# Optimization experiments

Hardware: AMD Instinct MI355X
Metric: run time of the kernel (lower is better)

Reference implementation:

```python
"""One inference step of a hybrid decoder trunk (DEPTH layers) serving two request groups with the same weights.

Layer (pre-RMSNorm, plain residual adds):
  x = x + 1/2 * SwiGLU_1(RMSNorm(x))                      # macaron half-step FFN before mixing
  h = RMSNorm(x); z = h @ w_in                            # ONE combined input projection
  z -> [q (8x64) | k (2x64) | v (2x64) | u (512) | gv (512)] # columns partitioned among head groups
  head group A: sliding-window (128) GQA with rotary + learned per-head sinks, banded 128-query blocks
  head group B: chunked gMLP spatial gating, chunks of 128: gelu(u) * (tril(W_s) @ RMSNorm(gelu(gv)) + b)
  x = x + w_out @ concat(RMSNorm(A), RMSNorm(B))           # ONE output projection
  x = x + 1/2 * SwiGLU_2(RMSNorm(x))                      # macaron half-step FFN after mixing
Final RMSNorm after the stack.

Inputs:
  x_prompt    (BATCH, SEQ, D_MODEL)            positions 0..SEQ-1
  x_sample    (DEC_BATCH, DEC_SEQ, D_MODEL)    positions PAST_LEN..PAST_LEN+DEC_SEQ-1
  cache_k_win (DEPTH, DEC_BATCH, min(WINDOW,PAST_LEN), N_KV, HEAD_DIM)  rotated keys of the last window positions
  cache_v_win (DEPTH, DEC_BATCH, min(WINDOW,PAST_LEN), N_KV, HEAD_DIM)
  weights (leading DEPTH axis except norm_final)
Outputs (tuple):
  y_prompt          (BATCH, SEQ, D_MODEL)
  y_sample          (DEC_BATCH, DEC_SEQ, D_MODEL)
  new_k_win_prompt  (DEPTH, BATCH, min(WINDOW,SEQ), N_KV, HEAD_DIM)
  new_v_win_prompt  (DEPTH, BATCH, min(WINDOW,SEQ), N_KV, HEAD_DIM)
  new_k_win_sample  (DEPTH, DEC_BATCH, min(WINDOW,PAST_LEN), N_KV, HEAD_DIM)
  new_v_win_sample  (DEPTH, DEC_BATCH, min(WINDOW,PAST_LEN), N_KV, HEAD_DIM)
  new_gv_prompt     (DEPTH, BATCH, CHUNK, G_HEADS, G_DIM)   gMLP v rows of the prompt's last chunk
  new_gv_sample     (DEPTH, DEC_BATCH, DEC_SEQ, G_HEADS, G_DIM)  gMLP v rows of the new chunk opened at PAST_LEN
"""
import jax, jax.numpy as jnp
from jax import lax

D_MODEL = 1024
BATCH = 4
SEQ = 4096
DEPTH = 1
DEC_BATCH = 128
DEC_SEQ = 4
PAST_LEN = 16384

D_MIX = D_MODEL
D_ATTN = D_MIX // 2
D_GMLP = D_MIX - D_ATTN
HEAD_DIM = 64
N_HEADS = D_ATTN // HEAD_DIM
N_KV = 2
GQA = N_HEADS // N_KV
WINDOW = 128
ROPE_THETA = 10000.0
CHUNK = 128
G_DIM = 64
G_HEADS = D_GMLP // G_DIM
D_FF = 2816
EPS = 1e-6
Q_W = N_HEADS * HEAD_DIM
KV_W = N_KV * HEAD_DIM
D_IN = Q_W + 2 * KV_W + 2 * D_GMLP


def _rmsnorm(x, g):
    xf = x.astype(jnp.float32)
    y = xf * lax.rsqrt(jnp.mean(xf * xf, axis=-1, keepdims=True) + EPS)
    return (y * g.astype(jnp.float32)).astype(x.dtype)


def _rope(x, pos):
    inv_freq = ROPE_THETA ** (-jnp.arange(0, HEAD_DIM, 2, dtype=jnp.float32) / HEAD_DIM)
    ang = pos.astype(jnp.float32)[:, None] * inv_freq[None, :]
    c = jnp.cos(ang)[:, None, :]
    s = jnp.sin(ang)[:, None, :]
    xf = x.astype(jnp.float32)
    x1, x2 = xf[..., :HEAD_DIM // 2], xf[..., HEAD_DIM // 2:]
    return jnp.concatenate([x1 * c - x2 * s, x2 * c + x1 * s], axis=-1).astype(x.dtype)


def _ffn_half(x, g, wg, wu, wd):
    h = _rmsnorm(x, g)
    return x + 0.5 * ((jax.nn.silu(h @ wg) * (h @ wu)) @ wd)


def _in_proj(h, w_in, g_v):
    z = h @ w_in
    lead = z.shape[:-1]
    i1 = Q_W
    i2 = i1 + KV_W
    i3 = i2 + KV_W
    i4 = i3 + D_GMLP
    q = z[..., :i1].reshape(*lead, N_HEADS, HEAD_DIM)
    k = z[..., i1:i2].reshape(*lead, N_KV, HEAD_DIM)
    v = z[..., i2:i3].reshape(*lead, N_KV, HEAD_DIM)
    u = jax.nn.gelu(z[..., i3:i4])
    gv = _rmsnorm(jax.nn.gelu(z[..., i4:]), g_v).reshape(*lead, G_HEADS, G_DIM)
    return q, k, v, u, gv


def _sink_attend(q, k, v, valid, sinks):
    s = jnp.einsum('...qkgd,...skd->...kgqs', q, k).astype(jnp.float32) * (HEAD_DIM ** -0.5)
    s = jnp.where(valid, s, -jnp.inf)
    sink = jnp.broadcast_to(sinks.astype(jnp.float32).reshape(N_KV, GQA, 1, 1), s.shape[:-1] + (1,))
    p = jax.nn.softmax(jnp.concatenate([s, sink], axis=-1), axis=-1)[..., :-1]
    return jnp.einsum('...kgqs,...skd->...qkgd', p.astype(v.dtype), v)


def _swa_prompt(q, k, v, sinks):
    B, S = q.shape[:2]
    nb = S // WINDOW
    qb = q.reshape(B, nb, WINDOW, N_KV, GQA, HEAD_DIM)
    kp = jnp.pad(k, ((0, 0), (WINDOW, 0), (0, 0), (0, 0)))
    vp = jnp.pad(v, ((0, 0), (WINDOW, 0), (0, 0), (0, 0)))
    kb = jnp.concatenate([kp[:, :S].reshape(B, nb, WINDOW, N_KV, HEAD_DIM),
                          k.reshape(B, nb, WINDOW, N_KV, HEAD_DIM)], axis=2)
    vb = jnp.concatenate([vp[:, :S].reshape(B, nb, WINDOW, N_KV, HEAD_DIM),
                          v.reshape(B, nb, WINDOW, N_KV, HEAD_DIM)], axis=2)
    qi = jnp.arange(WINDOW)
    sj = jnp.arange(2 * WINDOW)
    n = jnp.arange(nb)
    dist = WINDOW + qi[:, None] - sj[None, :]
    kpos = (n[:, None] - 1) * WINDOW + sj[None, :]
    valid = ((dist >= 0) & (dist < WINDOW))[None] & (kpos >= 0)[:, None, :]
    o = _sink_attend(qb, kb, vb, valid[None, :, None, None], sinks)
    return o.reshape(B, S, Q_W)


def _swa_sample(q, k_all, v_all, kpos, qpos, sinks):
    Bd, T = q.shape[:2]
    qg = q.reshape(Bd, T, N_KV, GQA, HEAD_DIM)
    dist = qpos[:, None] - kpos[None, :]
    valid = (dist >= 0) & (dist < WINDOW)
    o = _sink_attend(qg, k_all, v_all, valid, sinks)
    return o.reshape(Bd, T, Q_W)


def _gmlp(u, gv, ws, b_s):
    B, L = u.shape[:2]
    c = min(L, CHUNK)
    vb = gv.reshape(B, L // c, c, G_HEADS, G_DIM)
    mixed = jnp.einsum('hts,bnshd->bnthd', ws[:, :c, :c], vb) + b_s[:, :c].T[None, None, :, :, None]
    return u * mixed.reshape(B, L, D_GMLP)


def _out_proj(ya, yg, g_a, g_g, w_out):
    return jnp.concatenate([_rmsnorm(ya, g_a), _rmsnorm(yg, g_g)], axis=-1) @ w_out


def setup_inputs(seed: int = 0) -> dict:
    key = jax.random.key(seed)
    ks = jax.random.split(key, 24)
    f32 = jnp.float32
    w_buf = min(WINDOW, PAST_LEN)

    def nrm(k, shape, scale):
        return jax.random.normal(k, shape, f32) * scale

    def gain(k, shape):
        return 1.0 + 0.02 * jax.random.normal(k, shape, f32)

    return {
        "x_prompt": nrm(ks[0], (BATCH, SEQ, D_MODEL), 1.0),
        "x_sample": nrm(ks[1], (DEC_BATCH, DEC_SEQ, D_MODEL), 1.0),
        "cache_k_win": nrm(ks[2], (DEPTH, DEC_BATCH, w_buf, N_KV, HEAD_DIM), 1.0),
        "cache_v_win": nrm(ks[3], (DEPTH, DEC_BATCH, w_buf, N_KV, HEAD_DIM), 1.0),
        "norm_ffn1": gain(ks[4], (DEPTH, D_MODEL)),
        "ffn1_gate": nrm(ks[5], (DEPTH, D_MODEL, D_FF), D_MODEL ** -0.5),
        "ffn1_up": nrm(ks[6], (DEPTH, D_MODEL, D_FF), D_MODEL ** -0.5),
        "ffn1_down": nrm(ks[7], (DEPTH, D_FF, D_MODEL), D_FF ** -0.5),
        "norm_mix": gain(ks[8], (DEPTH, D_MODEL)),
        "w_in": nrm(ks[9], (DEPTH, D_MODEL, D_IN), D_MODEL ** -0.5),
        "attn_sinks": nrm(ks[10], (DEPTH, N_HEADS), 0.5),
        "gmlp_v_norm": gain(ks[11], (DEPTH, D_GMLP)),
        "gmlp_w_s": nrm(ks[12], (DEPTH, G_HEADS, CHUNK, CHUNK), CHUNK ** -0.5),
        "gmlp_b_s": gain(ks[13], (DEPTH, G_HEADS, CHUNK)),
        "norm_attn_out": gain(ks[14], (DEPTH, D_ATTN)),
        "norm_gmlp_out": gain(ks[15], (DEPTH, D_GMLP)),
        "w_out": nrm(ks[16], (DEPTH, D_MIX, D_MODEL), D_MIX ** -0.5),
        "norm_ffn2": gain(ks[17], (DEPTH, D_MODEL)),
        "ffn2_gate": nrm(ks[18], (DEPTH, D_MODEL, D_FF), D_MODEL ** -0.5),
        "ffn2_up": nrm(ks[19], (DEPTH, D_MODEL, D_FF), D_MODEL ** -0.5),
        "ffn2_down": nrm(ks[20], (DEPTH, D_FF, D_MODEL), D_FF ** -0.5),
        "norm_final": gain(ks[21], (D_MODEL,)),
    }


def reference(x_prompt, x_sample, cache_k_win, cache_v_win, norm_ffn1, ffn1_gate, ffn1_up, ffn1_down,
              norm_mix, w_in, attn_sinks, gmlp_v_norm, gmlp_w_s, gmlp_b_s, norm_attn_out, norm_gmlp_out,
              w_out, norm_ffn2, ffn2_gate, ffn2_up, ffn2_down, norm_final):
    S = x_prompt.shape[1]
    T = x_sample.shape[1]
    w_buf = cache_k_win.shape[2]
    pos_p = jnp.arange(S, dtype=jnp.int32)
    pos_s = PAST_LEN + jnp.arange(T, dtype=jnp.int32)
    kpos_s = jnp.concatenate([PAST_LEN - w_buf + jnp.arange(w_buf, dtype=jnp.int32), pos_s])
    tril = jnp.tril(jnp.ones((CHUNK, CHUNK), dtype=bool))

    hp, hs = x_prompt, x_sample
    kwp, vwp, kws, vws, gvp, gvs = [], [], [], [], [], []
    for l in range(DEPTH):
        hp = _ffn_half(hp, norm_ffn1[l], ffn1_gate[l], ffn1_up[l], ffn1_down[l])
        hs = _ffn_half(hs, norm_ffn1[l], ffn1_gate[l], ffn1_up[l], ffn1_down[l])
        ws = jnp.where(tril, gmlp_w_s[l], jnp.zeros((), gmlp_w_s.dtype))

        q, k, v, u, gv = _in_proj(_rmsnorm(hp, norm_mix[l]), w_in[l], gmlp_v_norm[l])
        q = _rope(q, pos_p)
        k = _rope(k, pos_p)
        ya = _swa_prompt(q, k, v, attn_sinks[l])
        yg = _gmlp(u, gv, ws, gmlp_b_s[l])
        hp = hp + _out_proj(ya, yg, norm_attn_out[l], norm_gmlp_out[l], w_out[l])
        kwp.append(k[:, -min(WINDOW, S):])
        vwp.append(v[:, -min(WINDOW, S):])
        gvp.append(gv[:, -CHUNK:])

        q, k, v, u, gv = _in_proj(_rmsnorm(hs, norm_mix[l]), w_in[l], gmlp_v_norm[l])
        q = _rope(q, pos_s)
        k = _rope(k, pos_s)
        k_all = jnp.concatenate([cache_k_win[l].astype(k.dtype), k], axis=1)
        v_all = jnp.concatenate([cache_v_win[l].astype(v.dtype), v], axis=1)
        ya = _swa_sample(q, k_all, v_all, kpos_s, pos_s, attn_sinks[l])
        yg = _gmlp(u, gv, ws, gmlp_b_s[l])
        hs = hs + _out_proj(ya, yg, norm_attn_out[l], norm_gmlp_out[l], w_out[l])
        kws.append(k_all[:, -w_buf:])
        vws.append(v_all[:, -w_buf:])
        gvs.append(gv)

        hp = _ffn_half(hp, norm_ffn2[l], ffn2_gate[l], ffn2_up[l], ffn2_down[l])
        hs = _ffn_half(hs, norm_ffn2[l], ffn2_gate[l], ffn2_up[l], ffn2_down[l])

    y_prompt = _rmsnorm(hp, norm_final)
    y_sample = _rmsnorm(hs, norm_final)
    return (y_prompt, y_sample, jnp.stack(kwp), jnp.stack(vwp), jnp.stack(kws), jnp.stack(vws),
            jnp.stack(gvp), jnp.stack(gvs))
```

## Files before the change

kernel.hip:

```cpp
#include <hip/hip_runtime.h>
#include <cstdio>
#include <cstdint>
#include <cmath>
namespace pg8 {
#define PG8_LAS __attribute__((address_space(3)))
typedef unsigned short bf16_t;
typedef short bf16x8 __attribute__((ext_vector_type(8)));
typedef float f32x4 __attribute__((ext_vector_type(4)));
typedef unsigned u32x4 __attribute__((ext_vector_type(4)));
constexpr int BM = 256, BK = 64, HALF = 128, HTB = HALF * BK * 2  , STAGE_BYTES = 8 * HTB, NXCD = 8, WGM = 8;

__host__ __device__ __forceinline__ int lds_byte(int r, int c) { const int st = (r >> 4) * 2 + (c >> 5), rr = r & 15, cc = c & 31, ob = rr * 64 + cc * 2; return st * 1024 + (ob ^ (((ob >> 9) & 1) << 5)); }
__host__ __device__ __forceinline__ void stage_rc(int b, int& R, int& C) { const int st = b / 1024, sb = b % 1024, swz = sb ^ (((sb >> 9) & 1) << 5); R = (st >> 1) * 16 + swz / 64; C = (st & 1) * 32 + (swz % 64) / 2; }
__host__ __device__ __forceinline__ int perm32(int rho) { const int n = rho >> 4, i = rho & 15; return 8 * (i >> 2) + 4 * n + (i & 3); }

struct Unit { int pm, pn; };
struct Gemm { const bf16_t* A; const bf16_t* Bt; int M, N, K; };

struct StaticOrder {
    int nM, nN, nwg, G, c;
    __host__ __device__ void init(int M, int N, int G_, int c_) { nM = M / BM; nN = N / BM; nwg = nM * nN; G = G_; c = c_; }
    __host__ __device__ bool next(int i, Unit& u) const {
        const long L = (long)i * G + c; if (L >= nwg) return false;
        int wgid = (int)L; { const int q = nwg / NXCD, r = nwg % NXCD, xcd = wgid % NXCD, off = wgid / NXCD; wgid = (xcd < r ? xcd * (q + 1) : r * (q + 1) + (xcd - r) * q) + off; }
        const int nig = WGM * nN, gid = wgid / nig, fm = gid * WGM, gsz = (nM - fm) < WGM ? (nM - fm) : WGM;
        u.pm = fm + ((wgid % nig) % gsz); u.pn = (wgid % nig) / gsz; return true;
    }
    __device__ __forceinline__ void a_ready(const Unit&) const {}
    __device__ __forceinline__ void done(const Unit&) const {}
};

__device__ __forceinline__ unsigned cvt_pk_bf16(float lo, float hi) { unsigned r; asm volatile("v_cvt_pk_bf16_f32 %0, %1, %2" : "=v"(r) : "v"(lo), "v"(hi)); return r; }
typedef float f32x2 __attribute__((ext_vector_type(2)));
constexpr float LOG2E = 1.4426950408889634f;
constexpr float RMS_EPS = 1e-6f;
__device__ __forceinline__ float xsum4(float s) { s += __shfl_xor(s, 16); s += __shfl_xor(s, 32); return s; }
__device__ __forceinline__ float row_rscale16(const float* ss, int row, int fq) {
    const f32x4 v = *(const f32x4*)(ss + (size_t)row * 16 + 4 * fq);
    const float s = xsum4((v[0] + v[1]) + (v[2] + v[3]));
    return __builtin_amdgcn_rsqf(s * (1.0f / 1024.0f) + RMS_EPS);
}
__device__ __forceinline__ float silu_mul(float g, float u) { return g * u * __builtin_amdgcn_rcpf(1.0f + __builtin_amdgcn_exp2f(-LOG2E * g)); }
__device__ __forceinline__ float gelu_tanh(float x) {
    const float t = x * (1.0f + 0.044715f * x * x);
    return x * __builtin_amdgcn_rcpf(1.0f + __builtin_amdgcn_exp2f(-2.0f * 0.7978845608028654f * LOG2E * t));
}
__device__ __forceinline__ u32x4 pack8(const f32x4& a, const f32x4& b) { u32x4 w; w.x = cvt_pk_bf16(a[0], a[1]); w.y = cvt_pk_bf16(a[2], a[3]); w.z = cvt_pk_bf16(b[0], b[1]); w.w = cvt_pk_bf16(b[2], b[3]); return w; }

template <bool SCALED> struct EpiSwiGLU {
    static constexpr bool PERM = true, AFTER_DRAIN = false;
    bf16_t* H; int ldh; const float* ss;
    __device__ __forceinline__ void operator()(const f32x4 (&acc)[2][2][4][2], const Unit& u, int wr, int wc, int fr, int fq) const {
        const int row0 = u.pm * BM + wr * 64 + fr, col0 = u.pn * HALF + wc * 32 + 8 * fq;
#pragma unroll
        for (int ai = 0; ai < 2; ++ai)
#pragma unroll
            for (int m = 0; m < 4; ++m) { const int row = row0 + ai * HALF + m * 16;
                float rs = 1.0f; if (SCALED) rs = row_rscale16(ss, row, fq);
                f32x4 h[2];
#pragma unroll
                for (int n = 0; n < 2; ++n) { const f32x4 g = acc[ai][0][m][n] * rs, v = acc[ai][1][m][n] * rs;
#pragma unroll
                    for (int i = 0; i < 4; ++i) h[n][i] = silu_mul(g[i], v[i]); }
                *(u32x4*)(H + (size_t)row * ldh + col0) = pack8(h[0], h[1]); }
    }
};

template <bool WB> struct EpiRes {
    static constexpr bool PERM = true, AFTER_DRAIN = false;
    const float* res_p; const float* res_s;
    int split_pm; float* X; bf16_t* XB; float* ss; float scale;
    __device__ __forceinline__ void operator()(const f32x4 (&acc)[2][2][4][2], const Unit& u, int wr, int wc, int fr, int fq) const {
        const int row0 = u.pm * BM + wr * 64 + fr, col0 = u.pn * BM + wc * 32 + 8 * fq;
        const float* rb = (u.pm < split_pm) ? res_p : res_s;
#pragma unroll
        for (int ai = 0; ai < 2; ++ai)
#pragma unroll
            for (int m = 0; m < 4; ++m) { const int row = row0 + ai * HALF + m * 16; const size_t off = (size_t)row * 1024 + col0; float q = 0.f;
#pragma unroll
                for (int bj = 0; bj < 2; ++bj) {
                    const f32x4 r0 = *(const f32x4*)(rb + off + bj * HALF), r1 = *(const f32x4*)(rb + off + bj * HALF + 4);
                    const f32x4 o0 = r0 + acc[ai][bj][m][0] * scale, o1 = r1 + acc[ai][bj][m][1] * scale;
                    q += (o0[0] * o0[0] + o0[1] * o0[1]) + (o0[2] * o0[2] + o0[3] * o0[3]); q += (o1[0] * o1[0] + o1[1] * o1[1]) + (o1[2] * o1[2] + o1[3] * o1[3]);
                    *(f32x4*)(X + off + bj * HALF) = o0; *(f32x4*)(X + off + bj * HALF + 4) = o1;
                    if (WB) *(u32x4*)(XB + off + bj * HALF) = pack8(o0, o1); }
                q = xsum4(q);
                if (fq == 0) ss[(size_t)row * 16 + u.pn * 4 + wc] = q; }
    }
};

struct EpiInProj {
    static constexpr bool PERM = true, AFTER_DRAIN = false;
    bf16_t* Z; const float* ss1; const float* rope; float* ssv; float* outb; long o_kp, o_ks, d_p, d_s;
    __device__ __forceinline__ void operator()(const f32x4 (&acc)[2][2][4][2], const Unit& u, int wr, int wc, int fr, int fq) const {
        const int row0 = u.pm * BM + wr * 64 + fr, pn = u.pn, cb = pn * BM + wc * 64 + 8 * fq;
        const bool rot = (pn < 2) || (pn == 2 && wc < 2);
#pragma unroll
        for (int ai = 0; ai < 2; ++ai)
#pragma unroll
            for (int m = 0; m < 4; ++m) { const int row = row0 + ai * HALF + m * 16;
                const float rs = row_rscale16(ss1, row, fq);
                f32x4 a0 = acc[ai][0][m][0] * rs, a1 = acc[ai][0][m][1] * rs, b0 = acc[ai][1][m][0] * rs, b1 = acc[ai][1][m][1] * rs;
                if (rot) {
                    const int pi = (row < 16384) ? (row & 4095) : (4096 + (row & 3));
                    const float* ct = rope + (size_t)pi * 64 + 8 * fq;
                    const f32x4 c0 = *(const f32x4*)(ct), c1 = *(const f32x4*)(ct + 4), s0 = *(const f32x4*)(ct + 32), s1 = *(const f32x4*)(ct + 36);
                    const f32x4 x0 = a0 * c0 - b0 * s0, x1 = a1 * c1 - b1 * s1, y0 = b0 * c0 + a0 * s0, y1 = b1 * c1 + a1 * s1;
                    a0 = x0; a1 = x1; b0 = y0; b1 = y1;
                    if (pn < 2) { const float qs = 0.125f * LOG2E; a0 = a0 * qs; a1 = a1 * qs; b0 = b0 * qs; b1 = b1 * qs; }
                } else if (pn >= 3) {
#pragma unroll
                    for (int i = 0; i < 4; ++i) { a0[i] = gelu_tanh(a0[i]); a1[i] = gelu_tanh(a1[i]); b0[i] = gelu_tanh(b0[i]); b1[i] = gelu_tanh(b1[i]); }
                    if (pn >= 5) {
                        float q = (a0[0] * a0[0] + a0[1] * a0[1]) + (a0[2] * a0[2] + a0[3] * a0[3]); q += (a1[0] * a1[0] + a1[1] * a1[1]) + (a1[2] * a1[2] + a1[3] * a1[3]);
                        q += (b0[0] * b0[0] + b0[1] * b0[1]) + (b0[2] * b0[2] + b0[3] * b0[3]); q += (b1[0] * b1[0] + b1[1] * b1[1]) + (b1[2] * b1[2] + b1[3] * b1[3]);
                        q = xsum4(q);
                        if (fq == 0) ssv[(size_t)row * 8 + (pn - 5) * 4 + wc] = q; }
                }
                if (pn == 2) {
                    const bool smp = (u.pm >= 64); float* ob = outb + (smp ? o_ks : o_kp) + ((wc >= 2) ? (smp ? d_s : d_p) : 0); const int kvh = wc & 1; bool wr_ = false; size_t o = 0;
                    if (u.pm >= 64) { const int bs = (row - 16384) >> 2, t = row & 3; o = ((size_t)(bs * 128 + 124 + t) * 2 + kvh) * 64 + 8 * fq; wr_ = true; }
                    else if ((u.pm & 15) == 15 && ai == 1) { const int bp = row >> 12, t = (row & 4095) - 3968; o = ((size_t)(bp * 128 + t) * 2 + kvh) * 64 + 8 * fq; wr_ = true; }
                    if (wr_) { *(f32x4*)(ob + o) = a0; *(f32x4*)(ob + o + 4) = a1; *(f32x4*)(ob + o + 32) = b0; *(f32x4*)(ob + o + 36) = b1; }
                }
                bf16_t* zr = Z + (size_t)row * 1792 + cb;
                *(u32x4*)(zr) = pack8(a0, a1); *(u32x4*)(zr + 32) = pack8(b0, b1); }
    }
};
template <class Epi, class Sched, bool ALIGN_EPI = false, bool SP2 = false>
__device__ __forceinline__ void gemm_phase(PG8_LAS unsigned char* lds, const Gemm g, const Sched& S, const Epi& E) {
    const int tid = threadIdx.x, wid = __builtin_amdgcn_readfirstlane(tid >> 6), lane = tid & 63, wr = wid >> 2, wc = wid & 3, fr = lane & 15, fq = lane >> 4;
    const int K = g.K, nt = K / BK;
    unsigned voffA[2], voffB[2];
#pragma unroll
    for (int i = 0; i < 2; ++i) { int R, C; stage_rc(tid * 16 + i * 8192, R, C); const int Rb = Epi::PERM ? ((R & ~31) + perm32(R & 31)) : R;
        voffA[i] = (unsigned)(R * K + C) * 2u; voffB[i] = (unsigned)(Rb * K + C) * 2u; }
    const size_t kstep = (size_t)(BK * 2);
    const size_t hstep = (size_t)HALF * K * 2;
    const size_t tstep = 2 * hstep;
    const unsigned ldsw = (unsigned)wid * 1024u;
    const int aoff = lds_byte(wr * 64 + fr, fq * 8), boff = lds_byte(wc * 32 + fr, fq * 8);
#define PG8_SA(b, h) (((b) * 2 + (h)) * HTB)
#define PG8_SB(b, h) ((4 + (b) * 2 + (h)) * HTB)
#define PG8_STAGE(bufoff, gbase, voff) do { _Pragma("unroll") for (int _i = 0; _i < 2; ++_i) \
        __builtin_amdgcn_global_load_lds((const unsigned*)((const char*)(gbase) + (voff)[_i]), (PG8_LAS unsigned*)(lds + (bufoff) + ldsw + _i * 8192), 16, 0, 0); } while (0)
#define PG8_LDA(dst, b, h) do { _Pragma("unroll") for (int m = 0; m < 4; ++m) _Pragma("unroll") for (int k = 0; k < 2; ++k) dst[m][k] = *(const PG8_LAS bf16x8*)(lds + PG8_SA(b, h) + aoff + m * 2048 + k * 1024); } while (0)
#define PG8_LDB(dst, b, h) do { _Pragma("unroll") for (int n = 0; n < 2; ++n) _Pragma("unroll") for (int k = 0; k < 2; ++k) dst[n][k] = *(const PG8_LAS bf16x8*)(lds + PG8_SB(b, h) + boff + n * 2048 + k * 1024); } while (0)
#define PG8_MMA(ai, bj, At, Bt) do { __builtin_amdgcn_s_setprio(1); _Pragma("unroll") for (int m = 0; m < 4; ++m) _Pragma("unroll") for (int n = 0; n < 2; ++n) _Pragma("unroll") for (int k = 0; k < 2; ++k) \
        acc[ai][bj][m][n] = __builtin_amdgcn_mfma_f32_16x16x32_bf16(Bt[n][k], At[m][k], acc[ai][bj][m][n], 0, 0, 0); __builtin_amdgcn_s_setprio(0); } while (0)
#define PG8_WAIT_V(n) asm volatile("s_waitcnt vmcnt(" #n ")" ::: "memory")
#define PG8_WAIT_L(n) asm volatile("s_waitcnt lgkmcnt(" #n ")" ::: "memory")
#define PG8_BAR __builtin_amdgcn_s_barrier()
#define PG8_SCHED __builtin_amdgcn_sched_barrier(0)
    Unit cur, nxt; int ui = 0;
// ... 225 lines not shown
    int tid, lane, wave;
    int vcu, G;
    const float* in[22]; float* out; unsigned char* ws;
};
__constant__ float c_inv_freq[32] = {
    1.000000000e+00f, 7.498942018e-01f, 5.623413324e-01f, 4.216965139e-01f, 3.162277639e-01f, 2.371373773e-01f, 1.778279394e-01f, 1.333521456e-01f,
    1.000000015e-01f, 7.498942316e-02f, 5.623413250e-02f, 4.216964915e-02f, 3.162277490e-02f, 2.371373773e-02f, 1.778279431e-02f, 1.333521400e-02f,
    9.999999776e-03f, 7.498942316e-03f, 5.623413250e-03f, 4.216964822e-03f, 3.162277630e-03f, 2.371373819e-03f, 1.778279431e-03f, 1.333521446e-03f,
    1.000000047e-03f, 7.498941850e-04f, 5.623413017e-04f, 4.216965172e-04f, 3.162277571e-04f, 2.371373703e-04f, 1.778279402e-04f, 1.333521504e-04f };

__device__ __forceinline__ void p0_transpose_item(const float* W, int K, int N, bf16* WT, int mode, const float* gk, LAS float* scr, int item, int lane) {
    const int nblk = N / 32, kb = item / nblk, nb = item % nblk, k0 = 64 * kb, n0 = 32 * nb;
    int rb = n0;
    if (mode == 1) rb = 256 * (n0 >> 7) + (n0 & 127);
    else if (mode == 2) rb = 256 * (n0 >> 7) + 128 + (n0 & 127);
    else if (mode == 3) rb = (n0 & ~0xE0) | (((n0 >> 5) & 1) << 7) | (((n0 >> 6) & 3) << 5);
#pragma unroll 8
    for (int i = 0; i < 32; ++i) { const int kk = 2 * i + (lane >> 5); scr[kk * 33 + (lane & 31)] = W[(size_t)(k0 + kk) * N + n0 + (lane & 31)]; }
    LDS_WAIT(); asm volatile("" ::: "memory");
    const int c = lane & 7;
    float g8[8];
#pragma unroll
    for (int e = 0; e < 8; ++e) g8[e] = gk ? gk[k0 + 8 * c + e] : 1.0f;
#pragma unroll
    for (int j = 0; j < 4; ++j) { const int n = (lane >> 3) + 8 * j; const LAS float* s = scr + (8 * c) * 33 + n;
        v4u o; o.x = pk2(s[0 * 33] * g8[0], s[1 * 33] * g8[1]); o.y = pk2(s[2 * 33] * g8[2], s[3 * 33] * g8[3]); o.z = pk2(s[4 * 33] * g8[4], s[5 * 33] * g8[5]); o.w = pk2(s[6 * 33] * g8[6], s[7 * 33] * g8[7]);
        *(GAS v4u*)(WT + (size_t)(rb + n) * K + k0 + 8 * c) = o; }
    LDS_WAIT(); asm volatile("" ::: "memory");
}
__device__ __forceinline__ void rms_row_to_bf16(int lane, const float* xrow, const float* gain, bf16* orow) {
    const GAS f32x4* xr = (const GAS f32x4*)xrow + lane; const GAS f32x4* gr = (const GAS f32x4*)gain + lane;
    f32x4 v[4]; float s = 0.f;
#pragma unroll
    for (int j = 0; j < 4; ++j) { v[j] = xr[64 * j]; s += (v[j].x * v[j].x + v[j].y * v[j].y) + (v[j].z * v[j].z + v[j].w * v[j].w); }
    const float rs = 1.0f / sqrtf(wave_sum(s) * (1.f / DM) + EPS);
    GAS unsigned long long* o8 = (GAS unsigned long long*)orow + lane;
#pragma unroll
    for (int j = 0; j < 4; ++j) { const f32x4 g = gr[64 * j]; o8[64 * j] = (unsigned long long)pk2(v[j].x * rs * g.x, v[j].y * rs * g.y) | ((unsigned long long)pk2(v[j].z * rs * g.z, v[j].w * rs * g.w) << 32); }
}
__device__ __forceinline__ void sincos_d(float ang, float& sn, float& cs) {
    const double x = (double)ang; const double kd = __builtin_rint(x * 0.63661977236758134308);
    const double r = __builtin_fma(-kd, 6.123233995736766036e-17, __builtin_fma(-kd, 1.5707963267948966192, x)); const double r2 = r * r;
    double ps = -7.6471637318198164759e-13; ps = ps * r2 + 1.6059043836821614599e-10; ps = ps * r2 - 2.5052108385441718775e-08; ps = ps * r2 + 2.7557319223985890653e-06; ps = ps * r2 - 1.9841269841269841270e-04;
    ps = ps * r2 + 8.3333333333333333333e-03; ps = ps * r2 - 1.6666666666666666667e-01; const double s = r + r * r2 * ps;
    double pc = 4.7794773323873852974e-14; pc = pc * r2 - 1.1470745597729724714e-11; pc = pc * r2 + 2.0876756987868098979e-09; pc = pc * r2 - 2.7557319223985890653e-07; pc = pc * r2 + 2.4801587301587301587e-05;
    pc = pc * r2 - 1.3888888888888888889e-03; pc = pc * r2 + 4.1666666666666666667e-02; pc = pc * r2 - 0.5; const double c = 1.0 + r2 * pc;
    const int q = (int)kd & 3;
    const double ss = (q & 1) ? c : s, cc = (q & 1) ? s : c;
    sn = (float)((q & 2) ? -ss : ss); cs = (float)(((q + 1) & 2) ? -cc : cc);
}
__device__ __forceinline__ void p0_prologue(Frame& F) {
    LAS float* scr = (LAS float*)(F.lds + RING_OFF + F.wave * 16384);
    const int gw = F.vcu * NWAVES + F.wave, NGW = F.G * NWAVES;
    bf16* Wgu1 = (bf16*)(F.ws + WS_WGU1); bf16* Wd1 = (bf16*)(F.ws + WS_WD1); bf16* Win = (bf16*)(F.ws + WS_WIN); bf16* Wout = (bf16*)(F.ws + WS_WOUT); bf16* Wgu2 = (bf16*)(F.ws + WS_WGU2); bf16* Wd2 = (bf16*)(F.ws + WS_WD2);
    constexpr int I_GU = (DM / 64) * (FF / 32), I_D = (FF / 64) * (DM / 32), I_IN = (DM / 64) * (DIN / 32), I_OUT = (DM / 64) * (DM / 32);
    constexpr int NITEMS = 4 * I_GU + 2 * I_D + I_IN + I_OUT;
    for (int it = gw; it < NITEMS; it += NGW) {
        int r = it;
        if (r < I_GU) { p0_transpose_item(F.in[5], DM, FF, Wgu1, 1, nullptr, scr, r, F.lane); continue; } r -= I_GU;
        if (r < I_GU) { p0_transpose_item(F.in[6], DM, FF, Wgu1, 2, nullptr, scr, r, F.lane); continue; } r -= I_GU;
        if (r < I_D) { p0_transpose_item(F.in[7], FF, DM, Wd1, 0, nullptr, scr, r, F.lane); continue; } r -= I_D;
        if (r < I_IN) { p0_transpose_item(F.in[9], DM, DIN, Win, 3, F.in[8], scr, r, F.lane); continue; } r -= I_IN;
        if (r < I_OUT) { p0_transpose_item(F.in[16], DM, DM, Wout, 0, nullptr, scr, r, F.lane); continue; } r -= I_OUT;
        if (r < I_GU) { p0_transpose_item(F.in[18], DM, FF, Wgu2, 1, F.in[17], scr, r, F.lane); continue; } r -= I_GU;
        if (r < I_GU) { p0_transpose_item(F.in[19], DM, FF, Wgu2, 2, F.in[17], scr, r, F.lane); continue; } r -= I_GU;
        p0_transpose_item(F.in[20], FF, DM, Wd2, 0, nullptr, scr, r, F.lane);
    }
    bf16* XB = (bf16*)(F.ws + WS_XB);
    for (int m = gw; m < M; m += NGW) { const float* xr = (m < MP) ? F.in[0] + (size_t)m * DM : F.in[1] + (size_t)(m - MP) * DM; rms_row_to_bf16(F.lane, xr, F.in[4], XB + (size_t)m * DM); }
    float* rope = (float*)(F.ws + WS_ROPE);
    const int gt = F.vcu * (NWAVES * 64) + F.tid, NGT = F.G * NWAVES * 64;
    for (int e = gt; e < 4100 * 32; e += NGT) { const int pi = e >> 5, i = e & 31; const int pos = pi < 4096 ? pi : 16384 + (pi - 4096);
        const float ang = (float)pos * c_inv_freq[i]; float sn, cs; sincos_d(ang, sn, cs); rope[pi * 64 + i] = cs; rope[pi * 64 + 32 + i] = sn; }
    bf16* tril = (bf16*)(F.ws + WS_TRIL);
    for (int e = gt; e < 8 * 128 * 128; e += NGT) { const int s = e & 127, t = (e >> 7) & 127; tril[e] = (bf16)f2bf(s <= t ? F.in[12][e] : 0.f); }
}

constexpr int KVS = 160;
constexpr int GVS = 1056;
typedef short v4i16_t __attribute__((ext_vector_type(4)));
__device__ __forceinline__ s16x4 vtr(LAS const unsigned char* p) { return __builtin_bit_cast(s16x4, __builtin_amdgcn_ds_read_tr16_b64_v4i16((LAS v4i16_t*)p)); }
__device__ __forceinline__ unsigned cvtpk(float lo, float hi) { unsigned r; asm volatile("v_cvt_pk_bf16_f32 %0, %1, %2" : "=v"(r) : "v"(lo), "v"(hi)); return r; }
#define MFMA16(a, b, c) __builtin_amdgcn_mfma_f32_16x16x32_bf16((a), (b), (c), 0, 0, 0)
template <int NF> __device__ __forceinline__ void attn_core(f32x4 (&o)[4], bf16x8 qf0, bf16x8 qf1, LAS const unsigned char* kp, LAS const unsigned char* vp, int slot0, int slot_lo, int slot_hi, float sink2) {
    f32x4 s[NF];
#pragma unroll
    for (int f = 0; f < NF; ++f) { const bf16x8 k0 = *(const LAS bf16x8*)(kp + f * 16 * KVS), k1 = *(const LAS bf16x8*)(kp + f * 16 * KVS + 64);
        s[f] = MFMA16(k0, qf0, ((f32x4){0.f, 0.f, 0.f, 0.f})); s[f] = MFMA16(k1, qf1, s[f]); }
    float mx = sink2;
#pragma unroll
    for (int f = 0; f < NF; ++f)
#pragma unroll
        for (int r = 0; r < 4; ++r) { const int slot = slot0 + 16 * f + r; const float v = (slot >= slot_lo && slot <= slot_hi) ? s[f][r] : -INFINITY; s[f][r] = v; mx = fmaxf(mx, v); }
    mx = fmaxf(mx, __shfl_xor(mx, 16)); mx = fmaxf(mx, __shfl_xor(mx, 32));
    float l = 0.f;
#pragma unroll
    for (int f = 0; f < NF; ++f)
#pragma unroll
        for (int r = 0; r < 4; ++r) { const float p = __builtin_amdgcn_exp2f(s[f][r] - mx); s[f][r] = p; l += p; }
    l = xs4(l) + __builtin_amdgcn_exp2f(sink2 - mx);
#pragma unroll
    for (int d0 = 0; d0 < 4; ++d0) o[d0] = (f32x4){0.f, 0.f, 0.f, 0.f};
#pragma unroll
    for (int kk = 0; kk < (NF + 1) / 2; ++kk) { const int f0 = 2 * kk, f1 = (2 * kk + 1 < NF) ? 2 * kk + 1 : f0; const bool two = (2 * kk + 1 < NF);
        v4u pw; pw.x = cvtpk(s[f0][0], s[f0][1]); pw.y = cvtpk(s[f0][2], s[f0][3]); pw.z = two ? cvtpk(s[f1][0], s[f1][1]) : 0u; pw.w = two ? cvtpk(s[f1][2], s[f1][3]) : 0u;
        const bf16x8 pb = __builtin_bit_cast(bf16x8, pw);
#pragma unroll
        for (int d0 = 0; d0 < 4; ++d0) { const s16x4 lo = vtr(vp + f0 * 16 * KVS + d0 * 32), hi = vtr(vp + f1 * 16 * KVS + d0 * 32);
            const bf16x8 va = (bf16x8){lo[0], lo[1], lo[2], lo[3], hi[0], hi[1], hi[2], hi[3]};
            o[d0] = MFMA16(va, pb, o[d0]); } }
    const float inv = 1.0f / l;
#pragma unroll
    for (int d0 = 0; d0 < 4; ++d0) o[d0] = o[d0] * inv;
}

__device__ __forceinline__ void p4_attn_unit(Frame& F, int b, int j) {
    const bf16* Z = (const bf16*)(F.ws + WS_Z); bf16* AO = (bf16*)(F.ws + WS_AO);
    LAS unsigned char* Kl = F.lds; LAS unsigned char* Vl = F.lds + 2 * 192 * KVS; LAS float* xch = (LAS float*)(F.lds + XCH_OFF);
    const int lane = F.lane, w = F.wave, g = lane >> 4, ql = lane & 15;
    const int kb0 = 64 * j - 128;
    for (int i = F.tid; i < 192 * 32; i += NWAVES * 64) { const int slot = i >> 5, within = i & 31, pos = kb0 + slot;
        v4u v = (v4u){0u, 0u, 0u, 0u};
        if (pos >= 0) v = *(const GAS v4u*)(Z + (size_t)(b * 4096 + pos) * DIN + ZK + within * 8);
        LAS unsigned char* dst = ((within & 16) ? Vl : Kl) + ((within >> 3) & 1) * (192 * KVS) + slot * KVS + (within & 7) * 16;
        *(LAS v4u*)dst = v; }
    __syncthreads();
    const int kvh = w >> 2; const float sink2 = F.in[10][w] * LOG2E_F;
    LAS const unsigned char* Kb = Kl + kvh * (192 * KVS); LAS const unsigned char* Vb = Vl + kvh * (192 * KVS);
    const int smin = (kb0 < 0) ? -kb0 : 0;
    f32x4 o[4][4];
#pragma unroll
    for (int qf = 0; qf < 4; ++qf) {
        const size_t m = (size_t)b * 4096 + 64 * j + 16 * qf + ql;
        const bf16x8 qf0 = *(const GAS bf16x8*)(Z + m * DIN + ZQ + w * 64 + 8 * g), qf1 = *(const GAS bf16x8*)(Z + m * DIN + ZQ + w * 64 + 32 + 8 * g);
        const int lo = 16 * qf + ql + 1;
        attn_core<9>(o[qf], qf0, qf1, Kb + (16 * qf + ql) * KVS + 16 * g, Vb + (16 * qf + 4 * g + (ql >> 2)) * KVS + 8 * (ql & 3), 16 * qf + 4 * g, lo > smin ? lo : smin, 16 * qf + ql + 128, sink2);
        float q = 0.f;
#pragma unroll
        for (int d0 = 0; d0 < 4; ++d0) q += (o[qf][d0][0] * o[qf][d0][0] + o[qf][d0][1] * o[qf][d0][1]) + (o[qf][d0][2] * o[qf][d0][2] + o[qf][d0][3] * o[qf][d0][3]);
        q = xs4(q);
        if (g == 0) xch[(16 * qf + ql) * 8 + w] = q;
    }
    __syncthreads();
    const float* ga = F.in[14];
#pragma unroll
    for (int qf = 0; qf < 4; ++qf) {
        const f32x4 t0 = *(const LAS f32x4*)(xch + (16 * qf + ql) * 8), t1 = *(const LAS f32x4*)(xch + (16 * qf + ql) * 8 + 4);
        const float tot = ((t0[0] + t0[1]) + (t0[2] + t0[3])) + ((t1[0] + t1[1]) + (t1[2] + t1[3]));
        const float ra = 1.0f / sqrtf(tot * (1.0f / 512.0f) + EPS);
        const size_t m = (size_t)b * 4096 + 64 * j + 16 * qf + ql;
#pragma unroll
        for (int d0 = 0; d0 < 4; ++d0) { const int col = w * 64 + 16 * d0 + 4 * g; const f32x4 gn = *(const GAS f32x4*)(ga + col); const f32x4 v = o[qf][d0] * ra * gn;
            v2u pk; pk.x = cvtpk(v[0], v[1]); pk.y = cvtpk(v[2], v[3]); *(GAS v2u*)(AO + m * DM + col) = pk; }
    }
    __syncthreads();
}

__device__ __forceinline__ void p4_gmlp_unit(Frame& F, int b, int hc) {
    const bf16* Z = (const bf16*)(F.ws + WS_Z); bf16* AO = (bf16*)(F.ws + WS_AO); const float* ssv = (const float*)(F.ws + WS_SSV); const bf16* tril = (const bf16*)(F.ws + WS_TRIL);
    LAS unsigned char* Gl = F.lds; LAS float* xch = (LAS float*)(F.lds + XCH_OFF);
    const int lane = F.lane, w = F.wave, g = lane >> 4, ql = lane & 15;
    const int n = hc >> 1, half = hc & 1, ns = 64 * (half + 1); const size_t m0 = (size_t)b * 4096 + 128 * n;
    {
        const int cc = F.tid & 63; const f32x4 gv0 = *(const GAS f32x4*)(F.in[11] + 8 * cc), gv1 = *(const GAS f32x4*)(F.in[11] + 8 * cc + 4);
        const bool wout = (n == 31 && half == 1); float* ogp = F.out + O_GP;
        for (int sr = w; sr < ns; sr += NWAVES) { const size_t m = m0 + sr;
// ... 75 lines not shown
        if (lane < 4) xch[lane * 8 + w] = q;
    }
    const int c = tid; float gvn[4], yg[4];
    {
        const float gvc = F.in[11][c]; float* ogs = F.out + O_GS + (size_t)b * 4 * 512;
#pragma unroll
        for (int s = 0; s < 4; ++s) { const size_t m = (size_t)MP + 4 * b + s;
            const f32x4 p0 = *(const GAS f32x4*)(ssv + m * 8), p1 = *(const GAS f32x4*)(ssv + m * 8 + 4);
            const float rs = 1.0f / sqrtf((((p0[0] + p0[1]) + (p0[2] + p0[3])) + ((p1[0] + p1[1]) + (p1[2] + p1[3]))) * (1.0f / 512.0f) + EPS);
            const float raw = __builtin_bit_cast(float, (unsigned)Z[m * DIN + ZG + c] << 16); gvn[s] = raw * rs * gvc; ogs[s * 512 + c] = gvn[s]; }
#pragma unroll
        for (int t = 0; t < 4; ++t) { const size_t m = (size_t)MP + 4 * b + t; float mix = F.in[13][w * 128 + t];
#pragma unroll
            for (int s = 0; s <= t; ++s) mix += F.in[12][((size_t)w * 128 + t) * 128 + s] * gvn[s];
            const float uu = __builtin_bit_cast(float, (unsigned)Z[m * DIN + ZU + c] << 16); yg[t] = uu * mix;
            const float q = wave_sum(yg[t] * yg[t]); if (lane == 0) xch2[t * 8 + w] = q; }
    }
    __syncthreads();
    if (w < 2) {
        const int h = 4 * w + hq; const size_t m = (size_t)MP + 4 * b + t_q;
        const float tot = xch[t_q * 8] + xch[t_q * 8 + 1]; const float ra = 1.0f / sqrtf(tot * (1.0f / 512.0f) + EPS);
#pragma unroll
        for (int d0 = 0; d0 < 4; ++d0) { const int col = h * 64 + 16 * d0 + 4 * g; const f32x4 gn = *(const GAS f32x4*)(F.in[14] + col); const f32x4 v = o[d0] * ra * gn;
            v2u pk; pk.x = cvtpk(v[0], v[1]); pk.y = cvtpk(v[2], v[3]); *(GAS v2u*)(AO + m * DM + col) = pk; }
    }
    {
        const float ggc = F.in[15][c];
#pragma unroll
        for (int t = 0; t < 4; ++t) { const size_t m = (size_t)MP + 4 * b + t; float tot = 0.f;
#pragma unroll
            for (int k = 0; k < 8; ++k) tot += xch2[t * 8 + k];
            const float rg = 1.0f / sqrtf(tot * (1.0f / 512.0f) + EPS); AO[m * DM + 512 + c] = (bf16)f2bf(yg[t] * rg * ggc); }
    }
    __syncthreads();
}

__device__ __forceinline__ void p8_final(Frame& F) {
    const int gw = F.vcu * NWAVES + F.wave, NGW = F.G * NWAVES; const float* ss3 = (const float*)(F.ws + WS_SS3); const GAS f32x4* gr = (const GAS f32x4*)F.in[21] + F.lane;
    f32x4 gn[4];
#pragma unroll
    for (int j = 0; j < 4; ++j) gn[j] = gr[64 * j];
    for (int m = gw; m < M; m += NGW) {
        const f32x4 p0 = *(const GAS f32x4*)(ss3 + (size_t)m * 16), p1 = *(const GAS f32x4*)(ss3 + (size_t)m * 16 + 4), p2 = *(const GAS f32x4*)(ss3 + (size_t)m * 16 + 8), p3 = *(const GAS f32x4*)(ss3 + (size_t)m * 16 + 12);
        const float tot = (((p0[0] + p0[1]) + (p0[2] + p0[3])) + ((p1[0] + p1[1]) + (p1[2] + p1[3]))) + (((p2[0] + p2[1]) + (p2[2] + p2[3])) + ((p3[0] + p3[1]) + (p3[2] + p3[3])));
        const float rs = 1.0f / sqrtf(tot * (1.0f / DM) + EPS);
        GAS f32x4* xr = (GAS f32x4*)(F.out + (size_t)m * DM) + F.lane;
#pragma unroll
        for (int j = 0; j < 4; ++j) xr[64 * j] = xr[64 * j] * rs * gn[j];
    }
}

struct Args { const float* in[22]; float* out; unsigned char* ws; int ph_lo, ph_hi, li, pad; };
__global__ void __launch_bounds__(NWAVES * 64, 2) mk_fwd(Args args) {
    extern __shared__ __attribute__((aligned(16))) unsigned char lds[];
    Frame F;
    F.lds = (LAS unsigned char*)lds;
    F.MISC = (volatile LAS unsigned*)(F.lds + MISC_OFF);
    F.tid = threadIdx.x; F.lane = F.tid & 63; F.wave = __builtin_amdgcn_readfirstlane(F.tid >> 6);
    F.G = gridDim.x; { const int bx = blockIdx.x; F.vcu = (F.G % 8 == 0) ? (bx % 8) * (F.G / 8) + bx / 8 : bx; }
    unsigned char* ws = args.ws; F.ws = ws; F.out = args.out;
    F.ctl = (gu32*)(ws + WS_CTL);
#pragma unroll
    for (int i = 0; i < 22; ++i) F.in[i] = args.in[i];
    for (int u = F.tid; u < (LDS_BYTES - LDSCTL_OFF) / 4; u += NWAVES * 64) ((LAS unsigned*)(F.lds + LDSCTL_OFF))[u] = 0u;
    __syncthreads();
    XcdBarrier bar; bar.bar = (unsigned*)(F.ctl + CW_BAR); bar.x = 0; bar.st = nullptr;
    if (N_LAUNCHES == 1) bar = xcd_barrier_post((unsigned*)(F.ctl + CW_BAR), F.MISC + 8);
#define GRID_BAR() do { if (N_LAUNCHES == 1) xcd_barrier(bar); } while (0)
    const int lo = args.ph_lo, hi = args.ph_hi;
#define IN(k) (lo <= (k) && (k) < hi)
#define BOTH(k) (IN(k) && IN((k) + 1))
    bf16* XB = (bf16*)(ws + WS_XB); bf16* HB = (bf16*)(ws + WS_H); bf16* ZB = (bf16*)(ws + WS_Z); bf16* AO = (bf16*)(ws + WS_AO);
    float* SS1 = (float*)(ws + WS_SS1); float* SS2 = (float*)(ws + WS_SS2); float* SS3 = (float*)(ws + WS_SS3); float* SSV = (float*)(ws + WS_SSV);
    float* X = F.out + O_Y;

    if (IN(0)) { p0_prologue(F); if (BOTH(0)) GRID_BAR(); }
    if (IN(1)) {
        pg8::Gemm g{XB, (const bf16*)(ws + WS_WGU1), M, NGU, DM}; pg8::StaticOrder S; S.init(M, NGU, F.G, (int)blockIdx.x);
        pg8::EpiSwiGLU<false> E{HB, FF, nullptr};
        pg8::gemm_phase<pg8::EpiSwiGLU<false>, pg8::StaticOrder, PG8_ALIGN, PG8_SP2>(F.lds + RING_OFF, g, S, E);
        if (BOTH(1)) GRID_BAR();
    }
    if (IN(2)) {
        pg8::Gemm g{HB, (const bf16*)(ws + WS_WD1), M, DM, FF}; pg8::StaticOrder S; S.init(M, DM, F.G, (int)blockIdx.x);
        pg8::EpiRes<true> E{F.in[0], F.in[1] - (size_t)MP * DM, MP / 256, X, XB, SS1, 0.5f};
        pg8::gemm_phase<pg8::EpiRes<true>, pg8::StaticOrder, PG8_ALIGN, PG8_SP2>(F.lds + RING_OFF, g, S, E);
        if (BOTH(2)) GRID_BAR();
    }
    if (IN(3)) {
        pg8::Gemm g{XB, (const bf16*)(ws + WS_WIN), M, DIN, DM}; pg8::StaticOrder S; S.init(M, DIN, F.G, (int)blockIdx.x);
        pg8::EpiInProj E{ZB, SS1, (const float*)(ws + WS_ROPE), SSV, F.out, (long)O_KP, (long)O_KS, (long)(O_VP - O_KP), (long)(O_VS - O_KS)};
        pg8::gemm_phase<pg8::EpiInProj, pg8::StaticOrder, PG8_ALIGN, PG8_SP2>(F.lds + RING_OFF, g, S, E);
        if (BOTH(3)) GRID_BAR();
    }
    if (IN(4)) {
        for (int u = F.vcu; u < 128; u += F.G) p4_sample_unit(F, u);
        for (int u = F.vcu; u < 256; u += F.G) p4_attn_unit(F, u >> 6, u & 63);
        for (int u = F.vcu; u < 256; u += F.G) p4_gmlp_unit(F, u >> 6, u & 63);
        if (BOTH(4)) GRID_BAR();
    }
    if (IN(5)) {
        pg8::Gemm g{AO, (const bf16*)(ws + WS_WOUT), M, DM, DM}; pg8::StaticOrder S; S.init(M, DM, F.G, (int)blockIdx.x);
        pg8::EpiRes<true> E{X, X, 1 << 30, X, XB, SS2, 1.0f};
        pg8::gemm_phase<pg8::EpiRes<true>, pg8::StaticOrder, PG8_ALIGN, PG8_SP2>(F.lds + RING_OFF, g, S, E);
        if (BOTH(5)) GRID_BAR();
    }
    if (IN(6)) {
        pg8::Gemm g{XB, (const bf16*)(ws + WS_WGU2), M, NGU, DM}; pg8::StaticOrder S; S.init(M, NGU, F.G, (int)blockIdx.x);
        pg8::EpiSwiGLU<true> E{HB, FF, SS2};
        pg8::gemm_phase<pg8::EpiSwiGLU<true>, pg8::StaticOrder, PG8_ALIGN, PG8_SP2>(F.lds + RING_OFF, g, S, E);
        if (BOTH(6)) GRID_BAR();
    }
    if (IN(7)) {
        pg8::Gemm g{HB, (const bf16*)(ws + WS_WD2), M, DM, FF}; pg8::StaticOrder S; S.init(M, DM, F.G, (int)blockIdx.x);
        pg8::EpiRes<false> E{X, X, 1 << 30, X, nullptr, SS3, 0.5f};
        pg8::gemm_phase<pg8::EpiRes<false>, pg8::StaticOrder, PG8_ALIGN, PG8_SP2>(F.lds + RING_OFF, g, S, E);
        if (BOTH(7)) GRID_BAR();
    }
    if (IN(8)) p8_final(F);
#undef IN
#undef BOTH
}

extern "C" void kernel_launch(void* const* d_in, const int* in_sizes, int n_in, void* d_out, int out_size, void* d_ws, size_t ws_size, hipStream_t stream) {
    static int grid = 0;
    if (grid == 0) {
        if (n_in != 22 || in_sizes[0] != MP * DM || out_size != (int)O_END || ws_size < WS_END) { fprintf(stderr, "kernel_launch: unexpected shapes (n_in %d, in0 %d, out %d, ws %zu); nothing launched\n", n_in, n_in > 0 ? in_sizes[0] : -1, out_size, ws_size); grid = -1; return; }
        int dev = 0, cus = 0, per_cu = 0;
        if (hipGetDevice(&dev) != hipSuccess || hipDeviceGetAttribute(&cus, hipDeviceAttributeMultiprocessorCount, dev) != hipSuccess) { fprintf(stderr, "kernel_launch: device query failed\n"); grid = -1; return; }
        if (hipFuncSetAttribute((const void*)mk_fwd, hipFuncAttributeMaxDynamicSharedMemorySize, LDS_BYTES) != hipSuccess) { fprintf(stderr, "kernel_launch: hipFuncSetAttribute failed\n"); grid = -1; return; }
        if (hipOccupancyMaxActiveBlocksPerMultiprocessor(&per_cu, (const void*)mk_fwd, NWAVES * 64, LDS_BYTES) != hipSuccess || per_cu < 1) { fprintf(stderr, "kernel_launch: occupancy query reports %d workgroups per CU\n", per_cu); grid = -1; (void)hipGetLastError(); return; }
        (void)hipGetLastError();
        grid = cus;
    }
    if (grid < 0) return;
    if (hipMemsetAsync((char*)d_ws + WS_CTL, 0, CTL_ZERO_BYTES, stream) != hipSuccess) { fprintf(stderr, "kernel_launch: hipMemsetAsync failed\n"); return; }
    Args a{};
    for (int i = 0; i < 22; ++i) a.in[i] = (const float*)d_in[i];
    a.out = (float*)d_out; a.ws = (unsigned char*)d_ws;
    for (int li = 0; li < N_LAUNCHES; ++li) {
        a.ph_lo = (N_LAUNCHES == 1) ? 0 : li; a.ph_hi = (N_LAUNCHES == 1) ? N_PHASES : li + 1; a.li = li;
        hipLaunchKernelGGL(mk_fwd, dim3(grid), dim3(NWAVES * 64), LDS_BYTES, stream, a);
        const hipError_t le = hipPeekAtLastError();
        if (le != hipSuccess) { fprintf(stderr, "kernel_launch: launch %d failed: %s\n", li, hipGetErrorName(le)); break; }
    }
}
```

Baseline: 944.4 us.

## Split sample rows out of N=1024 GEMMs into split-K mini GEMM tiles

The three N=1024 GEMMs (down-projection 1, output projection, down-projection 2) now run the big tiled path only over prompt rows. The 512 sample rows are handled by a new mini_gemm that splits K across 8 waves and reduces the partials through LDS, over 256 tiles of 32x64. The aim is better load balance: the sample rows alone fill only 2 row tiles of 256, so the fixed 256x256 grid wastes work and leaves a tail. The cost is extra LDS reduction and syncs, and B loads go straight from global memory with no LDS staging.

Result: faster. 832.3 us (-11.9%).

```diff
diff --git a/kernel.hip b/kernel.hip
--- a/kernel.hip
+++ b/kernel.hip
@@ -70,6 +70,12 @@
     static constexpr bool PERM = true, AFTER_DRAIN = false;
     const float* res_p; const float* res_s;
     int split_pm; float* X; bf16_t* XB; float* ss; float scale;
+    __device__ __forceinline__ float apply4(int row, int col, const f32x4& v) const {
+        const size_t off = (size_t)row * 1024 + col; const f32x4 r = *(const f32x4*)(res_s + off); const f32x4 o = r + v * scale;
+        *(f32x4*)(X + off) = o;
+        if (WB) { typedef unsigned u32x2_ __attribute__((ext_vector_type(2))); u32x2_ w; w.x = cvt_pk_bf16(o[0], o[1]); w.y = cvt_pk_bf16(o[2], o[3]); *(u32x2_*)(XB + off) = w; }
+        return (o[0] * o[0] + o[1] * o[1]) + (o[2] * o[2] + o[3] * o[3]);
+    }
     __device__ __forceinline__ void operator()(const f32x4 (&acc)[2][2][4][2], const Unit& u, int wr, int wc, int fr, int fq) const {
         const int row0 = u.pm * BM + wr * 64 + fr, col0 = u.pn * BM + wc * 32 + 8 * fq;
         const float* rb = (u.pm < split_pm) ? res_p : res_s;
@@ -461,6 +467,42 @@
 __device__ __forceinline__ s16x4 vtr(LAS const unsigned char* p) { return __builtin_bit_cast(s16x4, __builtin_amdgcn_ds_read_tr16_b64_v4i16((LAS v4i16_t*)p)); }
 __device__ __forceinline__ unsigned cvtpk(float lo, float hi) { unsigned r; asm volatile("v_cvt_pk_bf16_f32 %0, %1, %2" : "=v"(r) : "v"(lo), "v"(hi)); return r; }
 #define MFMA16(a, b, c) __builtin_amdgcn_mfma_f32_16x16x32_bf16((a), (b), (c), 0, 0, 0)
+template <int K, class Epi> __device__ __forceinline__ void mini_gemm(LAS unsigned char* lds, const bf16* A, const bf16* Bt, int rowbase, int tile, const Epi& E, int tid, int wave, int lane) {
+    constexpr int KW = K / 8, NKS = KW / 32; static_assert(KW % 32 == 0, "K / 8 must be a multiple of 32");
+    const int rt = tile >> 4, ct = tile & 15, g = lane >> 4, fr = lane & 15;
+    const bf16* ap = A + (size_t)(rt * 32 + fr) * K + wave * KW + 8 * g;
+    const bf16* bp = Bt + (size_t)(ct * 64 + fr) * K + wave * KW + 8 * g;
+    f32x4 acc[2][4];
+#pragma unroll
+    for (int i = 0; i < 2; ++i)
+#pragma unroll
+        for (int c = 0; c < 4; ++c) acc[i][c] = (f32x4){0.f, 0.f, 0.f, 0.f};
+#pragma unroll
+    for (int ks = 0; ks < NKS; ++ks) { bf16x8 a[2], b[4];
+#pragma unroll
+        for (int i = 0; i < 2; ++i) a[i] = *(const GAS bf16x8*)(ap + (size_t)i * 16 * K + ks * 32);
+#pragma unroll
+        for (int c = 0; c < 4; ++c) b[c] = *(const GAS bf16x8*)(bp + (size_t)c * 16 * K + ks * 32);
+#pragma unroll
+        for (int i = 0; i < 2; ++i)
+#pragma unroll
+            for (int c = 0; c < 4; ++c) acc[i][c] = MFMA16(b[c], a[i], acc[i][c]); }
+    LAS f32x4* P = (LAS f32x4*)lds;
+#pragma unroll
+    for (int i = 0; i < 2; ++i)
+#pragma unroll
+        for (int c = 0; c < 4; ++c) P[((wave * 2 + i) * 4 + c) * 64 + lane] = acc[i][c];
+    __syncthreads();
+    const int r = tid >> 4, cg = tid & 15; const int src = (((r >> 4) * 4 + (cg >> 2)) * 64) + (r & 15) + 16 * (cg & 3);
+    f32x4 sum = P[src];
+#pragma unroll
+    for (int w = 1; w < 8; ++w) sum = sum + P[w * 512 + src];
+    float q = E.apply4(rowbase + rt * 32 + r, ct * 64 + 4 * cg, sum);
+    q += __shfl_xor(q, 1); q += __shfl_xor(q, 2); q += __shfl_xor(q, 4); q += __shfl_xor(q, 8);
+    if (cg == 0) E.ss[(size_t)(rowbase + rt * 32 + r) * 16 + ct] = q;
+    __syncthreads();
+}
+
 template <int NF> __device__ __forceinline__ void attn_core(f32x4 (&o)[4], bf16x8 qf0, bf16x8 qf1, LAS const unsigned char* kp, LAS const unsigned char* vp, int slot0, int slot_lo, int slot_hi, float sink2) {
     f32x4 s[NF];
 #pragma unroll
@@ -702,9 +744,10 @@
         if (BOTH(1)) GRID_BAR();
     }
     if (IN(2)) {
-        pg8::Gemm g{HB, (const bf16*)(ws + WS_WD1), M, DM, FF}; pg8::StaticOrder S; S.init(M, DM, F.G, (int)blockIdx.x);
+        pg8::Gemm g{HB, (const bf16*)(ws + WS_WD1), MP, DM, FF}; pg8::StaticOrder S; S.init(MP, DM, F.G, (int)blockIdx.x);
         pg8::EpiRes<true> E{F.in[0], F.in[1] - (size_t)MP * DM, MP / 256, X, XB, SS1, 0.5f};
         pg8::gemm_phase<pg8::EpiRes<true>, pg8::StaticOrder, PG8_ALIGN, PG8_SP2>(F.lds + RING_OFF, g, S, E);
+        for (int t = F.vcu; t < 256; t += F.G) mini_gemm<FF>(F.lds + RING_OFF, HB + (size_t)MP * FF, (const bf16*)(ws + WS_WD1), MP, t, E, F.tid, F.wave, F.lane);
         if (BOTH(2)) GRID_BAR();
     }
     if (IN(3)) {
@@ -720,9 +763,10 @@
         if (BOTH(4)) GRID_BAR();
     }
     if (IN(5)) {
-        pg8::Gemm g{AO, (const bf16*)(ws + WS_WOUT), M, DM, DM}; pg8::StaticOrder S; S.init(M, DM, F.G, (int)blockIdx.x);
+        pg8::Gemm g{AO, (const bf16*)(ws + WS_WOUT), MP, DM, DM}; pg8::StaticOrder S; S.init(MP, DM, F.G, (int)blockIdx.x);
         pg8::EpiRes<true> E{X, X, 1 << 30, X, XB, SS2, 1.0f};
         pg8::gemm_phase<pg8::EpiRes<true>, pg8::StaticOrder, PG8_ALIGN, PG8_SP2>(F.lds + RING_OFF, g, S, E);
+        for (int t = F.vcu; t < 256; t += F.G) mini_gemm<DM>(F.lds + RING_OFF, AO + (size_t)MP * DM, (const bf16*)(ws + WS_WOUT), MP, t, E, F.tid, F.wave, F.lane);
         if (BOTH(5)) GRID_BAR();
     }
     if (IN(6)) {
@@ -732,9 +776,10 @@
         if (BOTH(6)) GRID_BAR();
     }
     if (IN(7)) {
-        pg8::Gemm g{HB, (const bf16*)(ws + WS_WD2), M, DM, FF}; pg8::StaticOrder S; S.init(M, DM, F.G, (int)blockIdx.x);
+        pg8::Gemm g{HB, (const bf16*)(ws + WS_WD2), MP, DM, FF}; pg8::StaticOrder S; S.init(MP, DM, F.G, (int)blockIdx.x);
         pg8::EpiRes<false> E{X, X, 1 << 30, X, nullptr, SS3, 0.5f};
         pg8::gemm_phase<pg8::EpiRes<false>, pg8::StaticOrder, PG8_ALIGN, PG8_SP2>(F.lds + RING_OFF, g, S, E);
+        for (int t = F.vcu; t < 256; t += F.G) mini_gemm<FF>(F.lds + RING_OFF, HB + (size_t)MP * FF, (const bf16*)(ws + WS_WD2), MP, t, E, F.tid, F.wave, F.lane);
         if (BOTH(7)) GRID_BAR();
     }
     if (IN(8)) p8_final(F);
```
